# Optimization experiments

Hardware: AMD Instinct MI355X
Metric: run time of the kernel (lower is better)

The kernel has to match this reference:

```python
"""Hybrid post-norm (DeepNorm) decoder layer with parallel head groups.

One layer = one mixer sub-layer. A single combined input projection of the
shared normalised stream feeds two parallel head groups:
  A) causal Conformer convolution module (GLU -> depthwise conv width 31 ->
     channel LayerNorm -> swish), Mamba-style SiLU-gated;
  B) chunked causal spatial-gating MLP (gMLP SGU, chunks of 128 positions,
     per-head masked lower-triangular 128x128 W_s), Mamba-style SiLU-gated.
Group outputs are concatenated and passed through one output projection; the
residual update is x <- LayerNorm(alpha*x + mix). A per-layer input embedding
p[i] is then projected to D_MODEL, gated by sigmoid of the stream and added.

Inputs:  x (BATCH, SEQ, D_MODEL), p (DEPTH, BATCH, SEQ, 256), weights stacked
         over DEPTH.
Output:  (BATCH, SEQ, D_MODEL)
"""
import jax, jax.numpy as jnp
from jax import lax

D_MODEL = 1024
BATCH = 2
SEQ = 8192
DEPTH = 1

D_PLE = 256
D_MIX = D_MODEL
D_CONV = D_MIX // 2
D_SGU = D_MIX - D_CONV
CONV_WIDTH = 31
N_SGU_HEADS = 8
SGU_HEAD_DIM = D_SGU // N_SGU_HEADS
CHUNK = 128
LN_EPS = 1e-5
ALPHA = (2 * DEPTH) ** 0.25
BETA = (8 * DEPTH) ** -0.25
D_IN = 3 * D_CONV + 3 * D_SGU


def _layer_norm(x, g, b):
    xf = x.astype(jnp.float32)
    mu = jnp.mean(xf, axis=-1, keepdims=True)
    var = jnp.mean(jnp.square(xf - mu), axis=-1, keepdims=True)
    y = (xf - mu) * lax.rsqrt(var + LN_EPS)
    return (y * g.astype(jnp.float32) + b.astype(jnp.float32)).astype(x.dtype)


def _causal_depthwise_conv(a, w, b):
    out = lax.conv_general_dilated(
        a, w[:, None, :].astype(a.dtype),
        window_strides=(1,),
        padding=[(CONV_WIDTH - 1, 0)],
        dimension_numbers=("NWC", "WIO", "NWC"),
        feature_group_count=a.shape[-1])
    return out + b


def _conformer_conv_branch(a_val, a_gate, a_z, conv_w, conv_b, ln_g, ln_b):
    a = a_val * jax.nn.sigmoid(a_gate)
    a = _causal_depthwise_conv(a, conv_w, conv_b)
    a = jax.nn.silu(_layer_norm(a, ln_g, ln_b))
    return a * jax.nn.silu(a_z)


def _chunked_sgu_branch(b_u, b_v, b_z, ln_g, ln_b, w_s, b_s):
    bsz, seq, _ = b_u.shape
    u = jax.nn.gelu(b_u, approximate=False)
    v = _layer_norm(jax.nn.gelu(b_v, approximate=False), ln_g, ln_b)
    vh = v.reshape(bsz, seq // CHUNK, CHUNK, N_SGU_HEADS, SGU_HEAD_DIM)
    mask = jnp.tril(jnp.ones((CHUNK, CHUNK), dtype=bool))
    w = jnp.where(mask[None], w_s, jnp.zeros((), w_s.dtype))
    sv = jnp.einsum("hts,bcshd->bcthd", w, vh)
    sv = sv + jnp.transpose(b_s)[None, None, :, :, None]
    sv = sv.reshape(bsz, seq, D_SGU)
    return (u * sv) * jax.nn.silu(b_z)


def setup_inputs(seed: int = 0) -> dict:
    key = jax.random.key(seed)
    ks = jax.random.split(key, 20)
    f32 = jnp.float32
    nrm = lambda k, shape, s: jax.random.normal(k, shape, f32) * s
    return {
        "x": nrm(ks[0], (BATCH, SEQ, D_MODEL), 1.0),
        "p": nrm(ks[1], (DEPTH, BATCH, SEQ, D_PLE), 1.0),
        "ln_emb_g": 1.0 + nrm(ks[2], (D_MODEL,), 0.02),
        "ln_emb_b": nrm(ks[3], (D_MODEL,), 0.02),
        "w_in": nrm(ks[4], (DEPTH, D_MODEL, D_IN), D_MODEL ** -0.5),
        "conv_w": nrm(ks[5], (DEPTH, CONV_WIDTH, D_CONV), CONV_WIDTH ** -0.5),
        "conv_b": nrm(ks[6], (DEPTH, D_CONV), 0.02),
        "conv_ln_g": 1.0 + nrm(ks[7], (DEPTH, D_CONV), 0.02),
        "conv_ln_b": nrm(ks[8], (DEPTH, D_CONV), 0.02),
        "sgu_ln_g": 1.0 + nrm(ks[9], (DEPTH, D_SGU), 0.02),
        "sgu_ln_b": nrm(ks[10], (DEPTH, D_SGU), 0.02),
        "w_s": nrm(ks[11], (DEPTH, N_SGU_HEADS, CHUNK, CHUNK), CHUNK ** -0.5),
        "b_s": 1.0 + nrm(ks[12], (DEPTH, N_SGU_HEADS, CHUNK), 0.02),
        "w_out": nrm(ks[13], (DEPTH, D_MIX, D_MODEL), BETA * D_MIX ** -0.5),
        "post_ln_g": 1.0 + nrm(ks[14], (DEPTH, D_MODEL), 0.02),
        "post_ln_b": nrm(ks[15], (DEPTH, D_MODEL), 0.02),
        "w_ple": nrm(ks[16], (DEPTH, D_PLE, D_MODEL), D_PLE ** -0.5),
        "w_ple_gate": nrm(ks[17], (DEPTH, D_MODEL, D_MODEL), D_MODEL ** -0.5),
        "b_ple_gate": nrm(ks[18], (DEPTH, D_MODEL), 0.02),
    }


def reference(x, p, ln_emb_g, ln_emb_b, w_in, conv_w, conv_b, conv_ln_g, conv_ln_b,
              sgu_ln_g, sgu_ln_b, w_s, b_s, w_out, post_ln_g, post_ln_b,
              w_ple, w_ple_gate, b_ple_gate):
    splits = [D_CONV, 2 * D_CONV, 3 * D_CONV, 3 * D_CONV + D_SGU, 3 * D_CONV + 2 * D_SGU]
    h = _layer_norm(x, ln_emb_g, ln_emb_b)
    for i in range(DEPTH):
        proj = jnp.einsum("bsd,de->bse", h, w_in[i])
        a_val, a_gate, a_z, b_u, b_v, b_z = jnp.split(proj, splits, axis=-1)
        y_a = _conformer_conv_branch(a_val, a_gate, a_z, conv_w[i], conv_b[i],
                                     conv_ln_g[i], conv_ln_b[i])
        y_b = _chunked_sgu_branch(b_u, b_v, b_z, sgu_ln_g[i], sgu_ln_b[i], w_s[i], b_s[i])
        y = jnp.concatenate([y_a, y_b], axis=-1)
        mix = jnp.einsum("bse,ed->bsd", y, w_out[i])
        h = _layer_norm(ALPHA * h + mix, post_ln_g[i], post_ln_b[i])
        pe = jnp.einsum("bsk,kd->bsd", p[i], w_ple[i])
        gate = jax.nn.sigmoid(jnp.einsum("bsd,de->bse", h, w_ple_gate[i]) + b_ple_gate[i])
        h = h + gate * pe
    return h
```

## Files before the change

kernel.hip:

```cpp
#include <hip/hip_runtime.h>
#include <hip/hip_cooperative_groups.h>
#include <cstdio>
#include <cstdint>
namespace cg = cooperative_groups;
namespace pg8 {
#define PG8_LAS __attribute__((address_space(3)))
typedef unsigned short bf16_t;
typedef short bf16x8 __attribute__((ext_vector_type(8)));
typedef float f32x4 __attribute__((ext_vector_type(4)));
typedef unsigned u32x4 __attribute__((ext_vector_type(4)));
constexpr int BM = 256, BK = 64, HALF = 128, HTB = HALF * BK * 2  , STAGE_BYTES = 8 * HTB, NXCD = 8, WGM = 8;

__host__ __device__ __forceinline__ int lds_byte(int r, int c) { const int st = (r >> 4) * 2 + (c >> 5), rr = r & 15, cc = c & 31, ob = rr * 64 + cc * 2; return st * 1024 + (ob ^ (((ob >> 9) & 1) << 5)); }
__host__ __device__ __forceinline__ void stage_rc(int b, int& R, int& C) { const int st = b / 1024, sb = b % 1024, swz = sb ^ (((sb >> 9) & 1) << 5); R = (st >> 1) * 16 + swz / 64; C = (st & 1) * 32 + (swz % 64) / 2; }
__host__ __device__ __forceinline__ int perm32(int rho) { const int n = rho >> 4, i = rho & 15; return 8 * (i >> 2) + 4 * n + (i & 3); }

struct Unit { int pm, pn; };
struct Gemm { const bf16_t* A; const bf16_t* Bt; int M, N, K; };

struct StaticOrder {
    int nM, nN, nwg, G, c;
    __host__ __device__ void init(int M, int N, int G_, int c_) { nM = M / BM; nN = N / BM; nwg = nM * nN; G = G_; c = c_; }
    __host__ __device__ bool next(int i, Unit& u) const {
        const long L = (long)i * G + c; if (L >= nwg) return false;
// ... 6 lines not shown
};

__device__ __forceinline__ unsigned cvt_pk_bf16(float lo, float hi) { unsigned r; asm volatile("v_cvt_pk_bf16_f32 %0, %1, %2" : "=v"(r) : "v"(lo), "v"(hi)); return r; }
typedef float f32x2 __attribute__((ext_vector_type(2)));
__device__ __forceinline__ f32x2 gelu_pk(f32x2 v) {
    const f32x2 av = __builtin_elementwise_abs(v), d = av * 0.2316418882f + 1.0f;
    f32x2 t; t.x = __builtin_amdgcn_rcpf(d.x); t.y = __builtin_amdgcn_rcpf(d.y);
    f32x2 q = t * 0.5307027145f + (-0.7265760135f); q = q * t + 0.7107068705f; q = q * t + (-0.142248368f); q = q * t + 0.127414796f; q = q * t;
    const f32x2 s = (v * v) * (-0.72134752044f);
    f32x2 e; e.x = __builtin_amdgcn_exp2f(s.x); e.y = __builtin_amdgcn_exp2f(s.y);
    const f32x2 m = v * (q * e), r = v - m;
    f32x2 o; o.x = v.x < 0.f ? m.x : r.x; o.y = v.y < 0.f ? m.y : r.y; return o;
}

template <int ACT  > struct EpiBf16 {
    static constexpr bool PERM = true, AFTER_DRAIN = false; static_assert(ACT == 0 || ACT == 1, "EpiBf16: ACT is 0 (none) or 1 (gelu_pk)");
    bf16_t* O; int ldc; const float* bias; int split_cols; size_t split_stride; float scale0;
    __device__ __forceinline__ void operator()(const f32x4 (&acc)[2][2][4][2], const Unit& u, int wr, int wc, int fr, int fq) const {
        const int row0 = u.pm * BM + wr * 64 + fr; int colt = u.pn * BM; bf16_t* base = O;
        float sc = 1.f; if (split_cols) { const int t = colt / split_cols; base += (size_t)t * split_stride; colt -= t * split_cols; if (t == 0) sc = scale0; }
        const int col0 = colt + wc * 32 + 8 * fq, bcol0 = u.pn * BM + wc * 32 + 8 * fq;
        f32x4 bv[2][2];
#pragma unroll
        for (int bj = 0; bj < 2; ++bj)
#pragma unroll
            for (int n = 0; n < 2; ++n) bv[bj][n] = bias ? *(const f32x4*)(bias + bcol0 + bj * HALF + 4 * n) : (f32x4){0.f, 0.f, 0.f, 0.f};
#pragma unroll
        for (int ai = 0; ai < 2; ++ai)
#pragma unroll
            for (int m = 0; m < 4; ++m) { bf16_t* rowp = base + (size_t)(row0 + ai * HALF + m * 16) * ldc + col0;
#pragma unroll
                for (int bj = 0; bj < 2; ++bj) { f32x4 v0 = acc[ai][bj][m][0] + bv[bj][0], v1 = acc[ai][bj][m][1] + bv[bj][1];
                    if (ACT == 1) { f32x2 a = gelu_pk((f32x2){v0[0], v0[1]}), b = gelu_pk((f32x2){v0[2], v0[3]}), c = gelu_pk((f32x2){v1[0], v1[1]}), d = gelu_pk((f32x2){v1[2], v1[3]});
                        v0 = (f32x4){a.x, a.y, b.x, b.y}; v1 = (f32x4){c.x, c.y, d.x, d.y}; }
                    v0 = v0 * sc; v1 = v1 * sc; u32x4 w; w.x = cvt_pk_bf16(v0[0], v0[1]); w.y = cvt_pk_bf16(v0[2], v0[3]); w.z = cvt_pk_bf16(v1[0], v1[1]); w.w = cvt_pk_bf16(v1[2], v1[3]);
                    *(u32x4*)(rowp + bj * HALF) = w; } }
    }
};
__device__ __forceinline__ float sigm(float x) { return __builtin_amdgcn_rcpf(1.0f + __builtin_amdgcn_exp2f(-1.44269504089f * x)); }
__device__ __forceinline__ f32x4 sigm4(f32x4 v) { return (f32x4){sigm(v[0]), sigm(v[1]), sigm(v[2]), sigm(v[3])}; }
__device__ __forceinline__ f32x4 gelu4(f32x4 v) { const f32x2 a = gelu_pk((f32x2){v[0], v[1]}), b = gelu_pk((f32x2){v[2], v[3]}); return (f32x4){a.x, a.y, b.x, b.y}; }
__device__ __forceinline__ u32x4 pack8(f32x4 v0, f32x4 v1) { u32x4 w; w.x = cvt_pk_bf16(v0[0], v0[1]); w.y = cvt_pk_bf16(v0[2], v0[3]); w.z = cvt_pk_bf16(v1[0], v1[1]); w.w = cvt_pk_bf16(v1[2], v1[3]); return w; }
__device__ __forceinline__ f32x4 unpk_lo(u32x4 w) { return (f32x4){__uint_as_float(w.x << 16), __uint_as_float(w.x & 0xffff0000u), __uint_as_float(w.y << 16), __uint_as_float(w.y & 0xffff0000u)}; }
__device__ __forceinline__ f32x4 unpk_hi(u32x4 w) { return (f32x4){__uint_as_float(w.z << 16), __uint_as_float(w.z & 0xffff0000u), __uint_as_float(w.w << 16), __uint_as_float(w.w & 0xffff0000u)}; }

struct EpiP1 {
    static constexpr bool PERM = true, AFTER_DRAIN = false;
    bf16_t *Ab, *SZ, *UG, *GV;
    __device__ __forceinline__ void operator()(const f32x4 (&acc)[2][2][4][2], const Unit& u, int wr, int wc, int fr, int fq) const {
        const int row0 = u.pm * BM + wr * 64 + fr, pn = u.pn, cl = wc * 32 + 8 * fq;
        if (pn < 4 || (pn >= 6 && pn < 10)) {
            const bool glu = pn < 4; bf16_t* base = glu ? Ab : UG; const int colt = 128 * (glu ? pn : pn - 6) + cl;
#pragma unroll
            for (int ai = 0; ai < 2; ++ai)
#pragma unroll
                for (int m = 0; m < 4; ++m) { bf16_t* rowp = base + (size_t)(row0 + ai * HALF + m * 16) * 512 + colt;
                    const f32x4 v0 = acc[ai][0][m][0], v1 = acc[ai][0][m][1], g0 = acc[ai][1][m][0], g1 = acc[ai][1][m][1];
                    f32x4 o0, o1;
                    if (glu) { o0 = v0 * sigm4(g0); o1 = v1 * sigm4(g1); }
                    else { o0 = gelu4(v0) * (g0 * sigm4(g0)); o1 = gelu4(v1) * (g1 * sigm4(g1)); }
                    *(u32x4*)rowp = pack8(o0, o1); }
        } else {
            const bool sil = pn < 6; bf16_t* base = sil ? SZ : GV; const int colt = 256 * (sil ? pn - 4 : pn - 10) + cl;
#pragma unroll
            for (int ai = 0; ai < 2; ++ai)
#pragma unroll
                for (int m = 0; m < 4; ++m) { bf16_t* rowp = base + (size_t)(row0 + ai * HALF + m * 16) * 512 + colt;
#pragma unroll
                    for (int bj = 0; bj < 2; ++bj) { const f32x4 v0 = acc[ai][bj][m][0], v1 = acc[ai][bj][m][1]; f32x4 o0, o1;
                        if (sil) { o0 = v0 * sigm4(v0); o1 = v1 * sigm4(v1); } else { o0 = gelu4(v0); o1 = gelu4(v1); }
                        *(u32x4*)(rowp + bj * HALF) = pack8(o0, o1); } }
        }
    }
};

struct EpiP3 {
    static constexpr bool PERM = true, AFTER_DRAIN = true;
    const bf16_t* H; bf16_t* RB; float* statsP; float alpha;
    __device__ __forceinline__ void fused(f32x4 (&acc)[2][2][4][2], const Unit& u, int wr, int wc, int fr, int fq, PG8_LAS unsigned char* lds, int wid, int lane) const {
        PG8_LAS f32x2* P = (PG8_LAS f32x2*)lds;
        const int col0 = u.pn * BM + wc * 32 + 8 * fq;
#pragma unroll
        for (int ai = 0; ai < 2; ++ai)
#pragma unroll
            for (int m = 0; m < 4; ++m) { const int r = ai * HALF + wr * 64 + m * 16 + fr; const size_t off = (size_t)(u.pm * BM + r) * 1024 + col0; float s1 = 0.f, s2 = 0.f;
#pragma unroll
                for (int bj = 0; bj < 2; ++bj) { const u32x4 hh = *(const u32x4*)(H + off + bj * HALF);
                    const f32x4 v0 = acc[ai][bj][m][0] + alpha * unpk_lo(hh), v1 = acc[ai][bj][m][1] + alpha * unpk_hi(hh);
                    *(u32x4*)(RB + off + bj * HALF) = pack8(v0, v1);
                    s1 += (v0[0] + v0[1]) + (v0[2] + v0[3]) + (v1[0] + v1[1]) + (v1[2] + v1[3]);
                    s2 += (v0[0] * v0[0] + v0[1] * v0[1]) + (v0[2] * v0[2] + v0[3] * v0[3]) + (v1[0] * v1[0] + v1[1] * v1[1]) + (v1[2] * v1[2] + v1[3] * v1[3]); }
                s1 += __shfl_xor(s1, 16); s1 += __shfl_xor(s1, 32); s2 += __shfl_xor(s2, 16); s2 += __shfl_xor(s2, 32);
                if (fq == 0) P[r * 4 + wc] = (f32x2){s1, s2}; }
        __syncthreads();
        const int tid = wid * 64 + lane;
        if (tid < 256) { const f32x2 a = P[tid * 4 + 0], b = P[tid * 4 + 1], c = P[tid * 4 + 2], d = P[tid * 4 + 3];
            *(f32x2*)(statsP + (size_t)(u.pm * BM + tid) * 8 + u.pn * 2) = (f32x2){(a.x + b.x) + (c.x + d.x), (a.y + b.y) + (c.y + d.y)}; }
    }
};

struct EpiP4 {
    static constexpr bool PERM = true, AFTER_DRAIN = true;
    const bf16_t* RB; const bf16_t* PE; const float* statsP; const float* cp1; const float* cp2; const float* bgate; const float* g; const float* b; float* out; float eps;
    __device__ __forceinline__ void fused(f32x4 (&acc)[2][2][4][2], const Unit& u, int wr, int wc, int fr, int fq, PG8_LAS unsigned char* lds, int wid, int lane) const {
        PG8_LAS float* C = (PG8_LAS float*)lds;
        PG8_LAS f32x2* T = (PG8_LAS f32x2*)(lds + 2048);
        const int tid = wid * 64 + lane;
        { const int col = tid & 255, which = tid >> 8; const float* cp = cp1 + which * (16 * 1024); float s = 0.f;
#pragma unroll
          for (int kb = 0; kb < 16; ++kb) s += cp[kb * 1024 + u.pn * BM + col];
          if (which) s += bgate[u.pn * BM + col];
          C[which * 256 + col] = s; }
        if (tid < 256) { const float* sp = statsP + (size_t)(u.pm * BM + tid) * 8; const f32x4 a = *(const f32x4*)sp, bq = *(const f32x4*)(sp + 4);
            const float s1 = (a[0] + a[2]) + (bq[0] + bq[2]), s2 = (a[1] + a[3]) + (bq[1] + bq[3]);
            const float mu = s1 * (1.0f / 1024.0f); float var = s2 * (1.0f / 1024.0f) - mu * mu; var = var < 0.f ? 0.f : var;
            T[tid] = (f32x2){mu, 1.0f / sqrtf(var + eps)}; }
        __syncthreads();
#pragma unroll
        for (int bj = 0; bj < 2; ++bj) {
            const int cl = wc * 32 + 8 * fq + bj * HALF, gc = u.pn * BM + cl;
            const f32x4 c1a = *(const PG8_LAS f32x4*)(C + cl), c1b = *(const PG8_LAS f32x4*)(C + cl + 4), c2a = *(const PG8_LAS f32x4*)(C + 256 + cl), c2b = *(const PG8_LAS f32x4*)(C + 256 + cl + 4);
            const f32x4 ga = *(const f32x4*)(g + gc), gb = *(const f32x4*)(g + gc + 4), ba = *(const f32x4*)(b + gc), bb = *(const f32x4*)(b + gc + 4);
#pragma unroll
            for (int ai = 0; ai < 2; ++ai)
#pragma unroll
                for (int m = 0; m < 4; ++m) { const int r = ai * HALF + wr * 64 + m * 16 + fr; const f32x2 sr = T[r]; const size_t off = (size_t)(u.pm * BM + r) * 1024 + gc;
                    const u32x4 rw = *(const u32x4*)(RB + off); const f32x4 r0 = unpk_lo(rw), r1 = unpk_hi(rw); const u32x4 pw = *(const u32x4*)(PE + off);
                    const f32x4 p0 = unpk_lo(pw), p1 = unpk_hi(pw);
                    const f32x4 gp0 = (acc[ai][bj][m][0] - sr.x * c1a) * sr.y + c2a, gp1 = (acc[ai][bj][m][1] - sr.x * c1b) * sr.y + c2b;
                    const f32x4 h0 = (r0 - sr.x) * sr.y * ga + ba, h1 = (r1 - sr.x) * sr.y * gb + bb;
                    *(f32x4*)(out + off) = h0 + sigm4(gp0) * p0; *(f32x4*)(out + off + 4) = h1 + sigm4(gp1) * p1; }
        }
    }
};

template <class Epi, class Sched, bool ALIGN_EPI = false, bool SP2 = false>
__device__ __forceinline__ void gemm_phase(PG8_LAS unsigned char* lds, const Gemm g, const Sched& S, const Epi& E) {
    int tid_ = threadIdx.x; asm volatile("" : "+v"(tid_));
    const int tid = tid_, wid = __builtin_amdgcn_readfirstlane(tid >> 6), lane = tid & 63, wr = wid >> 2, wc = wid & 3, fr = lane & 15, fq = lane >> 4;
    const int K = g.K, nt = K / BK;
    unsigned voffA[2], voffB[2];
#pragma unroll
    for (int i = 0; i < 2; ++i) { int R, C; stage_rc(tid * 16 + i * 8192, R, C); const int Rb = Epi::PERM ? ((R & ~31) + perm32(R & 31)) : R;
        voffA[i] = (unsigned)(R * K + C) * 2u; voffB[i] = (unsigned)(Rb * K + C) * 2u; }
    const size_t kstep = (size_t)(BK * 2);
    const size_t hstep = (size_t)HALF * K * 2;
    const size_t tstep = 2 * hstep;
    const unsigned ldsw = (unsigned)wid * 1024u;
    const int aoff = lds_byte(wr * 64 + fr, fq * 8), boff = lds_byte(wc * 32 + fr, fq * 8);
#define PG8_SA(b, h) (((b) * 2 + (h)) * HTB)
// ... 61 lines not shown
            PG8_LDA(At, 0, 1); PG8_STAGE(PG8_SA(0, 0), a2, voffA);
            PG8_BAR; PG8_WAIT_L(0); PG8_MMA(1, 0, At, B0); PG8_BAR; PG8_SCHED;
            PG8_STAGE(PG8_SB(0, 1), b2 + hstep, voffB);
            PG8_WAIT_V(6); PG8_BAR; PG8_MMA(1, 1, At, B1); PG8_BAR;
            PG8_LDB(B0, 1, 0); PG8_SCHED; PG8_LDA(At, 1, 0); PG8_STAGE(PG8_SA(0, 1), a2 + hstep, voffA);
            PG8_WAIT_L(8); PG8_BAR; PG8_WAIT_L(0); PG8_MMA(0, 0, At, B0); PG8_BAR; PG8_SCHED;
            PG8_LDB(B1, 1, 1); PG8_STAGE(PG8_SB(1, 0), b3, voffB);
            PG8_BAR; PG8_WAIT_L(0); PG8_MMA(0, 1, At, B1); PG8_BAR;
            PG8_LDA(At, 1, 1); PG8_STAGE(PG8_SA(1, 0), a3, voffA);
            PG8_BAR; PG8_WAIT_L(0); PG8_MMA(1, 0, At, B0); PG8_BAR; PG8_SCHED;
            PG8_STAGE(PG8_SB(1, 1), b3 + hstep, voffB);
            PG8_WAIT_V(6); PG8_BAR; PG8_MMA(1, 1, At, B1); PG8_BAR;
            }
        }
        if constexpr (ALIGN_EPI) { if (wr == 0) PG8_BAR; }
        if constexpr (!Epi::AFTER_DRAIN) { E(acc, cur, wr, wc, fr, fq); S.done(cur); }
        if (!has_next) break;
#pragma unroll
        for (int a = 0; a < 2; ++a)
#pragma unroll
            for (int b = 0; b < 2; ++b)
#pragma unroll
                for (int m = 0; m < 4; ++m)
#pragma unroll
                    for (int n = 0; n < 2; ++n) acc[a][b][m][n] = (f32x4){0.f, 0.f, 0.f, 0.f};
        cur = nxt; cA = nA; cB = nB; ++ui;
        if constexpr (ALIGN_EPI) { if (wr == 1) PG8_BAR; }
    }
    PG8_WAIT_V(0);
    if constexpr (!ALIGN_EPI) { if (wr == 0) PG8_BAR; }
    PG8_BAR;
    if constexpr (Epi::AFTER_DRAIN) { E.fused(acc, cur, wr, wc, fr, fq, lds, wid, lane); S.done(cur); }
#undef PG8_SA
#undef PG8_SB
#undef PG8_STAGE
#undef PG8_LDA
#undef PG8_LDB
#undef PG8_MMA
#undef PG8_WAIT_V
#undef PG8_WAIT_L
#undef PG8_BAR
#undef PG8_SCHED
}
}
#ifndef REP_SGU
#define REP_SGU 1
#endif
// ... 32 lines not shown

constexpr int NWAVES = 8, NTHR = 512;
constexpr int M = 16384, D = 1024, DIN = 3072, DPLE = 256, DC = 512, SEQ = 8192, CHUNK = 128, NHEAD = 8, CW = 31;
constexpr float LN_EPS = 1e-5f, ALPHA = 1.189207115002721f;
constexpr size_t MiB = 1u << 20;
constexpr size_t WS_CP1 = 0, WS_CP2 = 64 * 1024, WS_STATSP = 128 * 1024;
constexpr size_t WS_WSB = 1 * MiB;
constexpr size_t WS_WIN = 2 * MiB, WS_WOUT = 8 * MiB, WS_WG = 10 * MiB, WS_WPLE = 12 * MiB;
constexpr size_t WS_H = 16 * MiB, WS_PB = 48 * MiB, WS_PE = 56 * MiB, WS_Y = 88 * MiB, WS_RB = 120 * MiB;
constexpr size_t WS_AB = 152 * MiB, WS_SZ = 168 * MiB, WS_UG = 184 * MiB, WS_GV = 200 * MiB;
constexpr size_t WS_R = 152 * MiB;
constexpr size_t WS_END = 216 * MiB;
constexpr int LDS_BYTES = 147456;

__device__ __forceinline__ unsigned f2bf(float f) { unsigned u = __builtin_bit_cast(unsigned, f); return (u + 0x7fffu + ((u >> 16) & 1u)) >> 16; }
__device__ __forceinline__ unsigned pk2(float lo, float hi) { return f2bf(lo) | (f2bf(hi) << 16); }
__device__ __forceinline__ float bf_lo(unsigned u) { return __uint_as_float(u << 16); }
__device__ __forceinline__ float bf_hi(unsigned u) { return __uint_as_float(u & 0xffff0000u); }
__device__ __forceinline__ float wave_sum(float v) {
#pragma unroll
    for (int o = 1; o < 64; o <<= 1) v += __shfl_xor(v, o);
    return v;
}
__device__ __forceinline__ float sigm_f(float x) { return __builtin_amdgcn_rcpf(1.0f + __builtin_amdgcn_exp2f(-1.44269504089f * x)); }

#define GAS __attribute__((address_space(1)))
constexpr size_t WS_BAR = 768 * 1024, BAR_ZERO_BYTES = 16384;
constexpr int MISC_OFF = LDS_BYTES - 128;
#define XB_TMO      128
#define XB_XCNT(j)  (256  + 64 * (j))
#define XB_XSUB(j)  (1280 + 64 * (j))
#define XB_XGEN(j)  (2304 + 64 * (j))
#define XB_TOP      3328
#define XB_TOPGEN   3392
#define XCD_BAR_WORDS 3456
#define XB_SPIN_CAP (1u << 18)

// ... 82 lines not shown
        *(v4u*)(WT + (size_t)(drow + n) * K + k0 + 8 * c) = o; }
    if (GATE) { const int n = lane & 31, half = lane >> 5; float s1 = 0.f, s2 = 0.f;
#pragma unroll 8
        for (int kk = 0; kk < 32; ++kk) { const int k = 32 * half + kk; const float w = scr[k * 33 + n]; s1 += g[k0 + k] * w; s2 += b[k0 + k] * w; }
        s1 += __shfl_xor(s1, 32); s2 += __shfl_xor(s2, 32);
        if (lane < 32) { cp1[(k0 >> 6) * N + n0 + n] = s1; cp2[(k0 >> 6) * N + n0 + n] = s2; } }
    LDS_WAIT(); asm volatile("" ::: "memory");
}

__device__ __forceinline__ void p0_prologue(const Args& a, LAS unsigned char* lds, int wave, int lane) {
    unsigned char* ws = a.ws;
    LAS float* scr = (LAS float*)(lds + wave * 16384);
    const int gw = blockIdx.x * NWAVES + wave, NGW = gridDim.x * NWAVES;
    constexpr int I_IN = (D / 64) * (DIN / 32), I_OUT = (D / 64) * (D / 32), I_G = I_OUT, I_PLE = (DPLE / 64) * (D / 32);
    constexpr int NITEMS = I_IN + I_OUT + I_G + I_PLE;
    for (int it = gw; it < NITEMS; it += NGW) {
        int r = it;
        if (r < I_IN) { const int nblk = DIN / 32, kb = r / nblk, nb = r % nblk; tr_item<false>(a.in[4], D, DIN, (bf16*)(ws + WS_WIN), win_map(32 * nb), scr, 64 * kb, 32 * nb, lane, nullptr, nullptr, nullptr, nullptr); continue; } r -= I_IN;
        if (r < I_OUT) { const int nblk = D / 32, kb = r / nblk, nb = r % nblk; tr_item<false>(a.in[13], D, D, (bf16*)(ws + WS_WOUT), 32 * nb, scr, 64 * kb, 32 * nb, lane, nullptr, nullptr, nullptr, nullptr); continue; } r -= I_OUT;
        if (r < I_G) { const int nblk = D / 32, kb = r / nblk, nb = r % nblk; tr_item<true>(a.in[17], D, D, (bf16*)(ws + WS_WG), 32 * nb, scr, 64 * kb, 32 * nb, lane, a.in[14], a.in[15], (float*)(ws + WS_CP1), (float*)(ws + WS_CP2)); continue; } r -= I_G;
        { const int nblk = D / 32, kb = r / nblk, nb = r % nblk; tr_item<false>(a.in[16], DPLE, D, (bf16*)(ws + WS_WPLE), 32 * nb, scr, 64 * kb, 32 * nb, lane, nullptr, nullptr, nullptr, nullptr); }
    }
    {
        const float* x = a.in[0]; bf16* H = (bf16*)(ws + WS_H);
        f32x4 gg[4], bb[4];
#pragma unroll
        for (int j = 0; j < 4; ++j) { gg[j] = *(const f32x4*)(a.in[2] + 4 * lane + 256 * j); bb[j] = *(const f32x4*)(a.in[3] + 4 * lane + 256 * j); }
        for (int m = gw; m < M; m += 2 * NGW) {
            const int m2 = m + NGW; const bool has2 = m2 < M;
            const f32x4* xr = (const f32x4*)(x + (size_t)m * D) + lane; const f32x4* xr2 = (const f32x4*)(x + (size_t)(has2 ? m2 : m) * D) + lane;
            f32x4 v[4], u[4]; float s = 0.f, t = 0.f;
#pragma unroll
            for (int j = 0; j < 4; ++j) v[j] = xr[64 * j];
#pragma unroll
            for (int j = 0; j < 4; ++j) u[j] = xr2[64 * j];
#pragma unroll
            for (int j = 0; j < 4; ++j) { s += (v[j][0] + v[j][1]) + (v[j][2] + v[j][3]); t += (u[j][0] + u[j][1]) + (u[j][2] + u[j][3]); }
            const float mean = wave_sum(s) * (1.f / D), mean2 = wave_sum(t) * (1.f / D); float s2 = 0.f, t2 = 0.f;
#pragma unroll
            for (int j = 0; j < 4; ++j) { v[j] = v[j] - mean; s2 += (v[j][0] * v[j][0] + v[j][1] * v[j][1]) + (v[j][2] * v[j][2] + v[j][3] * v[j][3]);
                                          u[j] = u[j] - mean2; t2 += (u[j][0] * u[j][0] + u[j][1] * u[j][1]) + (u[j][2] * u[j][2] + u[j][3] * u[j][3]); }
            const float rstd = 1.f / sqrtf(wave_sum(s2) * (1.f / D) + LN_EPS), rstd2 = 1.f / sqrtf(wave_sum(t2) * (1.f / D) + LN_EPS);
            v2u* o8 = (v2u*)(H + (size_t)m * D) + lane;
#pragma unroll
            for (int j = 0; j < 4; ++j) { const f32x4 y = v[j] * rstd * gg[j] + bb[j]; o8[64 * j] = (v2u){pk2(y[0], y[1]), pk2(y[2], y[3])}; }
            if (has2) { v2u* o9 = (v2u*)(H + (size_t)m2 * D) + lane;
#pragma unroll
                for (int j = 0; j < 4; ++j) { const f32x4 y = u[j] * rstd2 * gg[j] + bb[j]; o9[64 * j] = (v2u){pk2(y[0], y[1]), pk2(y[2], y[3])}; } }
        }
    }
    {
        const float* p = a.in[1]; bf16* Pb = (bf16*)(ws + WS_PB);
        const int gt = blockIdx.x * NTHR + threadIdx.x, NGT = gridDim.x * NTHR;
        for (int i = gt; i < M * DPLE / 8; i += NGT) { const f32x4 a0 = *(const f32x4*)(p + (size_t)i * 8), a1 = *(const f32x4*)(p + (size_t)i * 8 + 4);
            *(v4u*)(Pb + (size_t)i * 8) = (v4u){pk2(a0[0], a0[1]), pk2(a0[2], a0[3]), pk2(a1[0], a1[1]), pk2(a1[2], a1[3])}; }
        const float* wsrc = a.in[11]; bf16* Wsb = (bf16*)(ws + WS_WSB);
        for (int i = gt; i < NHEAD * CHUNK * CHUNK / 8; i += NGT) { const int t = (i >> 4) & 127, s0 = (i & 15) * 8;
            const f32x4 a0 = *(const f32x4*)(wsrc + (size_t)i * 8), a1 = *(const f32x4*)(wsrc + (size_t)i * 8 + 4);
            float e[8] = {a0[0], a0[1], a0[2], a0[3], a1[0], a1[1], a1[2], a1[3]};
#pragma unroll
            for (int k = 0; k < 8; ++k) e[k] = (s0 + k <= t) ? e[k] : 0.f;
            *(v4u*)(Wsb + (size_t)i * 8) = (v4u){pk2(e[0], e[1]), pk2(e[2], e[3]), pk2(e[4], e[5]), pk2(e[6], e[7])}; }
    }
}

template <int J> struct ConvStep {
    static __device__ __forceinline__ void run(f32x2 (&acc)[16], const f32x2 (&w)[CW], const LAS unsigned char* p) {
        const unsigned d = *(const LAS unsigned*)(p + J * 1024); const f32x2 v = (f32x2){bf_lo(d), bf_hi(d)};
#pragma unroll
        for (int k = 0; k < CW; ++k) { const int t = J - k; if (t >= 0 && t < 16) acc[t] += w[k] * v; }
        ConvStep<J + 1>::run(acc, w, p);
    }
};
template <> struct ConvStep<46> { static __device__ __forceinline__ void run(f32x2 (&)[16], const f32x2 (&)[CW], const LAS unsigned char*) {} };
__device__ __forceinline__ void conv_item(LAS unsigned char* lds, int it, const bf16* Ab, const bf16* SZ, bf16* Y, const f32x2 (&w)[CW], f32x2 cb,
                                          const float* lng, const float* lnb, int tid, int wave, int lane) {
    const int m0 = it * 32, t0 = m0 & (SEQ - 1);
    LAS unsigned char* in = lds; LAS float* outt = (LAS float*)(lds + 65536);
    {
        v4u v[8];
#pragma unroll
        for (int i = 0; i < 8; ++i) { const int q = tid + i * NTHR, row = q >> 6, c16 = q & 63; v[i] = (v4u){0u, 0u, 0u, 0u};
            if (q < 62 * 64 && t0 - 30 + row >= 0) v[i] = *(const v4u*)(Ab + (size_t)(m0 - 30 + row) * DC + c16 * 8); }
#pragma unroll
        for (int i = 0; i < 8; ++i) { const int q = tid + i * NTHR, row = q >> 6, c16 = q & 63; if (q < 62 * 64) *(LAS v4u*)(in + row * 1024 + c16 * 16) = v[i]; }
    }
    __syncthreads();
    const int cp = tid & 255, rh = tid >> 8;
    f32x2 acc[16];
#pragma unroll
    for (int t = 0; t < 16; ++t) acc[t] = (f32x2){0.f, 0.f};
    ConvStep<0>::run(acc, w, in + (16 * rh) * 1024 + cp * 4);
#pragma unroll
    for (int t = 0; t < 16; ++t) *(LAS f32x2*)(outt + (16 * rh + t) * DC + 2 * cp) = acc[t] + cb;
    __syncthreads();
    {
        f32x4 gg[2], bb[2]; v2u zz[4][2];
#pragma unroll
        for (int j = 0; j < 2; ++j) { const int c = 4 * lane + 256 * j; gg[j] = *(const f32x4*)(lng + c); bb[j] = *(const f32x4*)(lnb + c);
#pragma unroll
            for (int rr = 0; rr < 4; ++rr) zz[rr][j] = *(const v2u*)(SZ + (size_t)(m0 + 4 * wave + rr) * DC + c); }
#pragma unroll
        for (int rr = 0; rr < 4; ++rr) { const int row = 4 * wave + rr; const size_t m = (size_t)(m0 + row);
            f32x4 v[2]; float s = 0.f;
#pragma unroll
            for (int j = 0; j < 2; ++j) { v[j] = *(const LAS f32x4*)(outt + row * DC + 4 * lane + 256 * j); s += (v[j][0] + v[j][1]) + (v[j][2] + v[j][3]); }
            const float mean = wave_sum(s) * (1.f / DC); float s2 = 0.f;
#pragma unroll
            for (int j = 0; j < 2; ++j) { v[j] = v[j] - mean; s2 += (v[j][0] * v[j][0] + v[j][1] * v[j][1]) + (v[j][2] * v[j][2] + v[j][3] * v[j][3]); }
            const float rstd = 1.f / sqrtf(wave_sum(s2) * (1.f / DC) + LN_EPS);
#pragma unroll
            for (int j = 0; j < 2; ++j) { const int c = 4 * lane + 256 * j;
                f32x4 y = v[j] * rstd * gg[j] + bb[j];
                y = (f32x4){y[0] * sigm_f(y[0]), y[1] * sigm_f(y[1]), y[2] * sigm_f(y[2]), y[3] * sigm_f(y[3])};
                y = y * (f32x4){bf_lo(zz[rr][j].x), bf_hi(zz[rr][j].x), bf_lo(zz[rr][j].y), bf_hi(zz[rr][j].y)};
                *(v2u*)(Y + m * D + c) = (v2u){pk2(y[0], y[1]), pk2(y[2], y[3])}; } }
// ... 57 lines not shown
                acc[tb][1] = __builtin_amdgcn_mfma_f32_16x16x32_bf16(vf[1][ks], wf[n], acc[tb][1], 0, 0, 0); ++n; }
#pragma unroll
        for (int tb = 0; tb < 8; ++tb) { const int t = 16 * tb + fr; const size_t m = (size_t)(m0 + t);
#pragma unroll
            for (int nb = 0; nb < 2; ++nb) { const int col = 256 * hh + dbase + 16 * nb + 4 * q; const v2u ug = ugv[tb][nb];
                const f32x4 o = (acc[tb][nb] + biasv[tb]) * (f32x4){bf_lo(ug.x), bf_hi(ug.x), bf_lo(ug.y), bf_hi(ug.y)};
                *(v2u*)(Y + m * D + DC + col) = (v2u){pk2(o[0], o[1]), pk2(o[2], o[3])}; } }
    }
    __syncthreads();
}

__device__ __forceinline__ void p2_mixer(const Args& a, LAS unsigned char* lds, int tid, int wave, int lane) {
    unsigned char* ws = a.ws;
    const bf16* Ab = (const bf16*)(ws + WS_AB); const bf16* SZ = (const bf16*)(ws + WS_SZ); const bf16* UG = (const bf16*)(ws + WS_UG); const bf16* GV = (const bf16*)(ws + WS_GV);
    bf16* Y = (bf16*)(ws + WS_Y);
    for (int rep = 0; rep < REP_SGU; ++rep)
    for (int it = blockIdx.x; it < M / CHUNK * 2; it += gridDim.x)
        sgu_item(lds, it, GV, UG, (const bf16*)(ws + WS_WSB), a.in[12], a.in[9], a.in[10], Y, tid, wave, lane);
    {
        const int cp = tid & 255;
        f32x2 w[CW];
#pragma unroll
        for (int k = 0; k < CW; ++k) w[k] = *(const f32x2*)(a.in[5] + k * DC + 2 * cp);
        const f32x2 cb = *(const f32x2*)(a.in[6] + 2 * cp);
        for (int rep = 0; rep < REP_CONV; ++rep)
        for (int it = blockIdx.x; it < M / 32; it += gridDim.x)
            conv_item(lds, it, Ab, SZ, Y, w, cb, a.in[7], a.in[8], tid, wave, lane);
    }
}

__global__ void __launch_bounds__(NTHR, 2) fwd_megakernel(Args a) {
    extern __shared__ __attribute__((aligned(16))) unsigned char lds_raw[];
    LAS unsigned char* lds = (LAS unsigned char*)lds_raw;
    cg::grid_group grid = cg::this_grid();
#define FRESH_IDS int tid = threadIdx.x; asm volatile("" : "+v"(tid)); const int lane = tid & 63, wave = __builtin_amdgcn_readfirstlane(tid >> 6); (void)lane; (void)wave;
    unsigned char* ws = a.ws;
    const int G = gridDim.x;
    if (threadIdx.x < 32) ((LAS unsigned*)(lds + MISC_OFF))[threadIdx.x] = 0u;
    __syncthreads();
    const XcdBarrier bar = xcd_barrier_post((unsigned*)(ws + WS_BAR), (volatile LAS unsigned*)(lds + MISC_OFF));
    if (ws == nullptr) grid.sync();
#define GRID_BAR() xcd_barrier(bar)
// ... 20 lines not shown
    }
#endif
    }
#endif
    GRID_BAR();

#ifndef NO_P2
    for (int rep = 0; rep < REP_P2; ++rep) { FRESH_IDS p2_mixer(a, lds, tid, wave, lane); }
#endif
    GRID_BAR();

#ifndef NO_P3
    for (int rep = 0; rep < REP_P3; ++rep)
    {
        pg8::Gemm g{(const bf16*)(ws + WS_Y), (const bf16*)(ws + WS_WOUT), M, D, D}; pg8::StaticOrder S; S.init(M, D, G, (int)blockIdx.x);
        pg8::EpiP3 E{(const bf16*)(ws + WS_H), (bf16*)(ws + WS_RB), (float*)(ws + WS_STATSP), ALPHA};
        pg8::gemm_phase<pg8::EpiP3, pg8::StaticOrder, false, PG8_SP2>(lds, g, S, E);
    }
#endif
    GRID_BAR();

#ifndef NO_P4
    for (int rep = 0; rep < REP_P4; ++rep)
    {
        pg8::Gemm g{(const bf16*)(ws + WS_RB), (const bf16*)(ws + WS_WG), M, D, D}; pg8::StaticOrder S; S.init(M, D, G, (int)blockIdx.x);
        pg8::EpiP4 E{(const bf16*)(ws + WS_RB), (const bf16*)(ws + WS_PE), (const float*)(ws + WS_STATSP), (const float*)(ws + WS_CP1), (const float*)(ws + WS_CP2), a.in[18], a.in[14], a.in[15], a.out, LN_EPS};
        pg8::gemm_phase<pg8::EpiP4, pg8::StaticOrder, false, PG8_SP2>(lds, g, S, E);
    }
#endif
}
// ... 22 lines not shown
```

Measured before the change: 331.0 us.

## Prefetch epilogue loads, pipeline conv tiles, XCD-local scheduling, DPP wave reductions

Several independent changes land together. The P3 and P4 epilogues now issue their residual and embedding loads ahead of use, and the conv mixer prefetches the next tile's input into registers while computing the current one. The LayerNorm prologue batches eight rows of x per wave, and both it and the SGU/conv work loops map work to blocks so each XCD handles a contiguous slice. wave_sum switches from shuffle-xor to DPP plus readlane, pk2 uses the hardware bf16 pack instruction, and the fp32-to-bf16 conversion of p is batched. The extra register pressure may lower occupancy, and the added REP and PROBE macros exist only for profiling.

```diff
diff --git a/kernel.hip b/kernel.hip
--- a/kernel.hip
+++ b/kernel.hip
@@ -44,7 +44,7 @@
 }
 
 template <int ACT  > struct EpiBf16 {
-    static constexpr bool PERM = true, AFTER_DRAIN = false; static_assert(ACT == 0 || ACT == 1, "EpiBf16: ACT is 0 (none) or 1 (gelu_pk)");
+    static constexpr bool PERM = true, AFTER_DRAIN = false; static constexpr int REP = 1; static_assert(ACT == 0 || ACT == 1, "EpiBf16: ACT is 0 (none) or 1 (gelu_pk)");
     bf16_t* O; int ldc; const float* bias; int split_cols; size_t split_stride; float scale0;
     __device__ __forceinline__ void operator()(const f32x4 (&acc)[2][2][4][2], const Unit& u, int wr, int wc, int fr, int fq) const {
         const int row0 = u.pm * BM + wr * 64 + fr; int colt = u.pn * BM; bf16_t* base = O;
@@ -67,6 +67,15 @@
                     *(u32x4*)(rowp + bj * HALF) = w; } }
     }
 };
+#ifndef REP_E1
+#define REP_E1 1
+#endif
+#ifndef REP_E3
+#define REP_E3 1
+#endif
+#ifndef REP_E4
+#define REP_E4 1
+#endif
 __device__ __forceinline__ float sigm(float x) { return __builtin_amdgcn_rcpf(1.0f + __builtin_amdgcn_exp2f(-1.44269504089f * x)); }
 __device__ __forceinline__ f32x4 sigm4(f32x4 v) { return (f32x4){sigm(v[0]), sigm(v[1]), sigm(v[2]), sigm(v[3])}; }
 __device__ __forceinline__ f32x4 gelu4(f32x4 v) { const f32x2 a = gelu_pk((f32x2){v[0], v[1]}), b = gelu_pk((f32x2){v[2], v[3]}); return (f32x4){a.x, a.y, b.x, b.y}; }
@@ -75,7 +84,7 @@
 __device__ __forceinline__ f32x4 unpk_hi(u32x4 w) { return (f32x4){__uint_as_float(w.z << 16), __uint_as_float(w.z & 0xffff0000u), __uint_as_float(w.w << 16), __uint_as_float(w.w & 0xffff0000u)}; }
 
 struct EpiP1 {
-    static constexpr bool PERM = true, AFTER_DRAIN = false;
+    static constexpr bool PERM = true, AFTER_DRAIN = false; static constexpr int REP = REP_E1;
     bf16_t *Ab, *SZ, *UG, *GV;
     __device__ __forceinline__ void operator()(const f32x4 (&acc)[2][2][4][2], const Unit& u, int wr, int wc, int fr, int fq) const {
         const int row0 = u.pm * BM + wr * 64 + fr, pn = u.pn, cl = wc * 32 + 8 * fq;
@@ -105,17 +114,26 @@
 };
 
 struct EpiP3 {
-    static constexpr bool PERM = true, AFTER_DRAIN = true;
+    static constexpr bool PERM = true, AFTER_DRAIN = true; static constexpr int REP = REP_E3;
     const bf16_t* H; bf16_t* RB; float* statsP; float alpha;
     __device__ __forceinline__ void fused(f32x4 (&acc)[2][2][4][2], const Unit& u, int wr, int wc, int fr, int fq, PG8_LAS unsigned char* lds, int wid, int lane) const {
         PG8_LAS f32x2* P = (PG8_LAS f32x2*)lds;
         const int col0 = u.pn * BM + wc * 32 + 8 * fq;
+        const size_t off0 = (size_t)(u.pm * BM + wr * 64 + fr) * 1024 + col0;
+        u32x4 hv[2][4][2];
 #pragma unroll
         for (int ai = 0; ai < 2; ++ai)
 #pragma unroll
-            for (int m = 0; m < 4; ++m) { const int r = ai * HALF + wr * 64 + m * 16 + fr; const size_t off = (size_t)(u.pm * BM + r) * 1024 + col0; float s1 = 0.f, s2 = 0.f;
-#pragma unroll
-                for (int bj = 0; bj < 2; ++bj) { const u32x4 hh = *(const u32x4*)(H + off + bj * HALF);
+            for (int m = 0; m < 4; ++m)
+#pragma unroll
+                for (int bj = 0; bj < 2; ++bj) hv[ai][m][bj] = *(const u32x4*)(H + off0 + (size_t)(ai * HALF + m * 16) * 1024 + bj * HALF);
+        asm volatile("" ::: "memory");
+#pragma unroll
+        for (int ai = 0; ai < 2; ++ai)
+#pragma unroll
+            for (int m = 0; m < 4; ++m) { const int r = ai * HALF + wr * 64 + m * 16 + fr; const size_t off = off0 + (size_t)(ai * HALF + m * 16) * 1024; float s1 = 0.f, s2 = 0.f;
+#pragma unroll
+                for (int bj = 0; bj < 2; ++bj) { const u32x4 hh = hv[ai][m][bj];
                     const f32x4 v0 = acc[ai][bj][m][0] + alpha * unpk_lo(hh), v1 = acc[ai][bj][m][1] + alpha * unpk_hi(hh);
                     *(u32x4*)(RB + off + bj * HALF) = pack8(v0, v1);
                     s1 += (v0[0] + v0[1]) + (v0[2] + v0[3]) + (v1[0] + v1[1]) + (v1[2] + v1[3]);
@@ -130,12 +148,17 @@
 };
 
 struct EpiP4 {
-    static constexpr bool PERM = true, AFTER_DRAIN = true;
+    static constexpr bool PERM = true, AFTER_DRAIN = true; static constexpr int REP = REP_E4;
     const bf16_t* RB; const bf16_t* PE; const float* statsP; const float* cp1; const float* cp2; const float* bgate; const float* g; const float* b; float* out; float eps;
     __device__ __forceinline__ void fused(f32x4 (&acc)[2][2][4][2], const Unit& u, int wr, int wc, int fr, int fq, PG8_LAS unsigned char* lds, int wid, int lane) const {
         PG8_LAS float* C = (PG8_LAS float*)lds;
         PG8_LAS f32x2* T = (PG8_LAS f32x2*)(lds + 2048);
         const int tid = wid * 64 + lane;
+        const size_t off0 = (size_t)(u.pm * BM + wr * 64 + fr) * 1024 + u.pn * BM + wc * 32 + 8 * fq;
+        u32x4 rw[2][2], pw[2][2];
+#define P4_LOAD(s) do { _Pragma("unroll") for (int mm = 0; mm < 2; ++mm) { const size_t o_ = off0 + (size_t)((((s) >> 1) & 1) * HALF + (((s) & 1) * 2 + mm) * 16) * 1024 + ((s) >> 2) * HALF; \
+            rw[(s) & 1][mm] = *(const u32x4*)(RB + o_); pw[(s) & 1][mm] = *(const u32x4*)(PE + o_); } } while (0)
+        P4_LOAD(0);
         { const int col = tid & 255, which = tid >> 8; const float* cp = cp1 + which * (16 * 1024); float s = 0.f;
 #pragma unroll
           for (int kb = 0; kb < 16; ++kb) s += cp[kb * 1024 + u.pn * BM + col];
@@ -152,18 +175,27 @@
             const f32x4 c1a = *(const PG8_LAS f32x4*)(C + cl), c1b = *(const PG8_LAS f32x4*)(C + cl + 4), c2a = *(const PG8_LAS f32x4*)(C + 256 + cl), c2b = *(const PG8_LAS f32x4*)(C + 256 + cl + 4);
             const f32x4 ga = *(const f32x4*)(g + gc), gb = *(const f32x4*)(g + gc + 4), ba = *(const f32x4*)(b + gc), bb = *(const f32x4*)(b + gc + 4);
 #pragma unroll
-            for (int ai = 0; ai < 2; ++ai)
-#pragma unroll
-                for (int m = 0; m < 4; ++m) { const int r = ai * HALF + wr * 64 + m * 16 + fr; const f32x2 sr = T[r]; const size_t off = (size_t)(u.pm * BM + r) * 1024 + gc;
-                    const u32x4 rw = *(const u32x4*)(RB + off); const f32x4 r0 = unpk_lo(rw), r1 = unpk_hi(rw); const u32x4 pw = *(const u32x4*)(PE + off);
-                    const f32x4 p0 = unpk_lo(pw), p1 = unpk_hi(pw);
+            for (int s4 = 0; s4 < 4; ++s4) {
+                const int s = bj * 4 + s4, ai = s4 >> 1, mh = s4 & 1;
+                if (s + 1 < 8) P4_LOAD(s + 1);
+                asm volatile("" ::: "memory");
+#pragma unroll
+                for (int mm = 0; mm < 2; ++mm) { const int m = 2 * mh + mm, r = ai * HALF + wr * 64 + m * 16 + fr; const f32x2 sr = T[r]; const size_t off = off0 + (size_t)(ai * HALF + m * 16) * 1024 + bj * HALF;
+                    const f32x4 r0 = unpk_lo(rw[s & 1][mm]), r1 = unpk_hi(rw[s & 1][mm]), p0 = unpk_lo(pw[s & 1][mm]), p1 = unpk_hi(pw[s & 1][mm]);
                     const f32x4 gp0 = (acc[ai][bj][m][0] - sr.x * c1a) * sr.y + c2a, gp1 = (acc[ai][bj][m][1] - sr.x * c1b) * sr.y + c2b;
                     const f32x4 h0 = (r0 - sr.x) * sr.y * ga + ba, h1 = (r1 - sr.x) * sr.y * gb + bb;
                     *(f32x4*)(out + off) = h0 + sigm4(gp0) * p0; *(f32x4*)(out + off + 4) = h1 + sigm4(gp1) * p1; }
+            }
         }
+#undef P4_LOAD
     }
 };
 
+
+struct EpiNone {
+    static constexpr bool PERM = true, AFTER_DRAIN = false; static constexpr int REP = 1;
+    __device__ __forceinline__ void operator()(const f32x4 (&acc)[2][2][4][2], const Unit& u, int wr, int wc, int fr, int fq) const { asm volatile("" :: "v"(acc[0][0][0][0]), "v"(acc[1][1][3][1])); }
+};
 template <class Epi, class Sched, bool ALIGN_EPI = false, bool SP2 = false>
 __device__ __forceinline__ void gemm_phase(PG8_LAS unsigned char* lds, const Gemm g, const Sched& S, const Epi& E) {
     int tid_ = threadIdx.x; asm volatile("" : "+v"(tid_));
@@ -255,7 +287,7 @@
             }
         }
         if constexpr (ALIGN_EPI) { if (wr == 0) PG8_BAR; }
-        if constexpr (!Epi::AFTER_DRAIN) { E(acc, cur, wr, wc, fr, fq); S.done(cur); }
+        if constexpr (!Epi::AFTER_DRAIN) { E(acc, cur, wr, wc, fr, fq); if constexpr (Epi::REP > 1) { asm volatile("" ::: "memory"); E(acc, cur, wr, wc, fr, fq); } S.done(cur); }
         if (!has_next) break;
 #pragma unroll
         for (int a = 0; a < 2; ++a)
@@ -271,7 +303,7 @@
     PG8_WAIT_V(0);
     if constexpr (!ALIGN_EPI) { if (wr == 0) PG8_BAR; }
     PG8_BAR;
-    if constexpr (Epi::AFTER_DRAIN) { E.fused(acc, cur, wr, wc, fr, fq, lds, wid, lane); S.done(cur); }
+    if constexpr (Epi::AFTER_DRAIN) { E.fused(acc, cur, wr, wc, fr, fq, lds, wid, lane); if constexpr (Epi::REP > 1) { __syncthreads(); E.fused(acc, cur, wr, wc, fr, fq, lds, wid, lane); } S.done(cur); }
 #undef PG8_SA
 #undef PG8_SB
 #undef PG8_STAGE
@@ -334,13 +366,21 @@
 constexpr int LDS_BYTES = 147456;
 
 __device__ __forceinline__ unsigned f2bf(float f) { unsigned u = __builtin_bit_cast(unsigned, f); return (u + 0x7fffu + ((u >> 16) & 1u)) >> 16; }
-__device__ __forceinline__ unsigned pk2(float lo, float hi) { return f2bf(lo) | (f2bf(hi) << 16); }
+__device__ __forceinline__ unsigned pk2(float lo, float hi) { unsigned r; asm volatile("v_cvt_pk_bf16_f32 %0, %1, %2" : "=v"(r) : "v"(lo), "v"(hi)); return r; }
 __device__ __forceinline__ float bf_lo(unsigned u) { return __uint_as_float(u << 16); }
 __device__ __forceinline__ float bf_hi(unsigned u) { return __uint_as_float(u & 0xffff0000u); }
+template <int CTRL> __device__ __forceinline__ float dpp_addc(float v) {
+    return v + __builtin_bit_cast(float, __builtin_amdgcn_update_dpp(0, __builtin_bit_cast(int, v), CTRL, 0xF, 0xF, true));
+}
 __device__ __forceinline__ float wave_sum(float v) {
-#pragma unroll
-    for (int o = 1; o < 64; o <<= 1) v += __shfl_xor(v, o);
-    return v;
+    v = dpp_addc<0xB1>(v);
+    v = dpp_addc<0x4E>(v);
+    v = dpp_addc<0x141>(v);
+    v = dpp_addc<0x140>(v);
+    const int vi = __builtin_bit_cast(int, v);
+    const float r0 = __builtin_bit_cast(float, __builtin_amdgcn_readlane(vi, 0)), r1 = __builtin_bit_cast(float, __builtin_amdgcn_readlane(vi, 16)),
+                r2 = __builtin_bit_cast(float, __builtin_amdgcn_readlane(vi, 32)), r3 = __builtin_bit_cast(float, __builtin_amdgcn_readlane(vi, 48));
+    return (r0 + r1) + (r2 + r3);
 }
 __device__ __forceinline__ float sigm_f(float x) { return __builtin_amdgcn_rcpf(1.0f + __builtin_amdgcn_exp2f(-1.44269504089f * x)); }
 
@@ -453,6 +493,14 @@
     const int gw = blockIdx.x * NWAVES + wave, NGW = gridDim.x * NWAVES;
     constexpr int I_IN = (D / 64) * (DIN / 32), I_OUT = (D / 64) * (D / 32), I_G = I_OUT, I_PLE = (DPLE / 64) * (D / 32);
     constexpr int NITEMS = I_IN + I_OUT + I_G + I_PLE;
+    const float* x = a.in[0]; bf16* H = (bf16*)(ws + WS_H);
+    f32x4 xv[8][4];
+    const bool xl = (gridDim.x % 8 == 0) && (M / 8) % (int)gridDim.x == 0;
+    const int rbase = xl ? (int)(blockIdx.x % 8) * (M / 8) + (int)(blockIdx.x / 8) * NWAVES + wave : gw, rstep = xl ? (int)gridDim.x : NGW, rend = xl ? (int)(blockIdx.x % 8 + 1) * (M / 8) : M;
+#pragma unroll
+    for (int r = 0; r < 8; ++r) { const int mr = rbase + r * rstep; const f32x4* xr = (const f32x4*)(x + (size_t)(mr < rend ? mr : rbase) * D) + lane;
+#pragma unroll
+        for (int j = 0; j < 4; ++j) xv[r][j] = xr[64 * j]; }
     for (int it = gw; it < NITEMS; it += NGW) {
         int r = it;
         if (r < I_IN) { const int nblk = DIN / 32, kb = r / nblk, nb = r % nblk; tr_item<false>(a.in[4], D, DIN, (bf16*)(ws + WS_WIN), win_map(32 * nb), scr, 64 * kb, 32 * nb, lane, nullptr, nullptr, nullptr, nullptr); continue; } r -= I_IN;
@@ -461,38 +509,40 @@
         { const int nblk = D / 32, kb = r / nblk, nb = r % nblk; tr_item<false>(a.in[16], DPLE, D, (bf16*)(ws + WS_WPLE), 32 * nb, scr, 64 * kb, 32 * nb, lane, nullptr, nullptr, nullptr, nullptr); }
     }
     {
-        const float* x = a.in[0]; bf16* H = (bf16*)(ws + WS_H);
         f32x4 gg[4], bb[4];
 #pragma unroll
         for (int j = 0; j < 4; ++j) { gg[j] = *(const f32x4*)(a.in[2] + 4 * lane + 256 * j); bb[j] = *(const f32x4*)(a.in[3] + 4 * lane + 256 * j); }
-        for (int m = gw; m < M; m += 2 * NGW) {
-            const int m2 = m + NGW; const bool has2 = m2 < M;
-            const f32x4* xr = (const f32x4*)(x + (size_t)m * D) + lane; const f32x4* xr2 = (const f32x4*)(x + (size_t)(has2 ? m2 : m) * D) + lane;
-            f32x4 v[4], u[4]; float s = 0.f, t = 0.f;
-#pragma unroll
-            for (int j = 0; j < 4; ++j) v[j] = xr[64 * j];
-#pragma unroll
-            for (int j = 0; j < 4; ++j) u[j] = xr2[64 * j];
-#pragma unroll
-            for (int j = 0; j < 4; ++j) { s += (v[j][0] + v[j][1]) + (v[j][2] + v[j][3]); t += (u[j][0] + u[j][1]) + (u[j][2] + u[j][3]); }
-            const float mean = wave_sum(s) * (1.f / D), mean2 = wave_sum(t) * (1.f / D); float s2 = 0.f, t2 = 0.f;
-#pragma unroll
-            for (int j = 0; j < 4; ++j) { v[j] = v[j] - mean; s2 += (v[j][0] * v[j][0] + v[j][1] * v[j][1]) + (v[j][2] * v[j][2] + v[j][3] * v[j][3]);
-                                          u[j] = u[j] - mean2; t2 += (u[j][0] * u[j][0] + u[j][1] * u[j][1]) + (u[j][2] * u[j][2] + u[j][3] * u[j][3]); }
-            const float rstd = 1.f / sqrtf(wave_sum(s2) * (1.f / D) + LN_EPS), rstd2 = 1.f / sqrtf(wave_sum(t2) * (1.f / D) + LN_EPS);
-            v2u* o8 = (v2u*)(H + (size_t)m * D) + lane;
-#pragma unroll
-            for (int j = 0; j < 4; ++j) { const f32x4 y = v[j] * rstd * gg[j] + bb[j]; o8[64 * j] = (v2u){pk2(y[0], y[1]), pk2(y[2], y[3])}; }
-            if (has2) { v2u* o9 = (v2u*)(H + (size_t)m2 * D) + lane;
-#pragma unroll
-                for (int j = 0; j < 4; ++j) { const f32x4 y = u[j] * rstd2 * gg[j] + bb[j]; o9[64 * j] = (v2u){pk2(y[0], y[1]), pk2(y[2], y[3])}; } }
+        for (int m = rbase; m < rend; m += 8 * rstep) {
+            if (m != rbase) {
+#pragma unroll
+                for (int r = 0; r < 8; ++r) { const int mr = m + r * rstep; const f32x4* xr = (const f32x4*)(x + (size_t)(mr < rend ? mr : m) * D) + lane;
+#pragma unroll
+                    for (int j = 0; j < 4; ++j) xv[r][j] = xr[64 * j]; }
+            }
+#pragma unroll
+            for (int r = 0; r < 8; ++r) { float s = 0.f;
+#pragma unroll
+                for (int j = 0; j < 4; ++j) s += (xv[r][j][0] + xv[r][j][1]) + (xv[r][j][2] + xv[r][j][3]);
+                const float mean = wave_sum(s) * (1.f / D); float s2 = 0.f;
+#pragma unroll
+                for (int j = 0; j < 4; ++j) { xv[r][j] = xv[r][j] - mean; s2 += (xv[r][j][0] * xv[r][j][0] + xv[r][j][1] * xv[r][j][1]) + (xv[r][j][2] * xv[r][j][2] + xv[r][j][3] * xv[r][j][3]); }
+                const float rstd = 1.f / sqrtf(wave_sum(s2) * (1.f / D) + LN_EPS);
+                if (m + r * rstep < rend) { v2u* o8 = (v2u*)(H + (size_t)(m + r * rstep) * D) + lane;
+#pragma unroll
+                    for (int j = 0; j < 4; ++j) { const f32x4 y = xv[r][j] * rstd * gg[j] + bb[j]; o8[64 * j] = (v2u){pk2(y[0], y[1]), pk2(y[2], y[3])}; } } }
         }
     }
     {
         const float* p = a.in[1]; bf16* Pb = (bf16*)(ws + WS_PB);
         const int gt = blockIdx.x * NTHR + threadIdx.x, NGT = gridDim.x * NTHR;
-        for (int i = gt; i < M * DPLE / 8; i += NGT) { const f32x4 a0 = *(const f32x4*)(p + (size_t)i * 8), a1 = *(const f32x4*)(p + (size_t)i * 8 + 4);
-            *(v4u*)(Pb + (size_t)i * 8) = (v4u){pk2(a0[0], a0[1]), pk2(a0[2], a0[3]), pk2(a1[0], a1[1]), pk2(a1[2], a1[3])}; }
+        for (int i0 = gt; i0 < M * DPLE / 8; i0 += 4 * NGT) {
+            f32x4 a0[4], a1[4];
+#pragma unroll
+            for (int r = 0; r < 4; ++r) { const int i = i0 + r * NGT; const bool ok = i < M * DPLE / 8; const size_t o = (size_t)(ok ? i : i0) * 8; a0[r] = *(const f32x4*)(p + o); a1[r] = *(const f32x4*)(p + o + 4); }
+#pragma unroll
+            for (int r = 0; r < 4; ++r) { const int i = i0 + r * NGT; if (i < M * DPLE / 8)
+                *(v4u*)(Pb + (size_t)i * 8) = (v4u){pk2(a0[r][0], a0[r][1]), pk2(a0[r][2], a0[r][3]), pk2(a1[r][0], a1[r][1]), pk2(a1[r][2], a1[r][3])}; }
+        }
         const float* wsrc = a.in[11]; bf16* Wsb = (bf16*)(ws + WS_WSB);
         for (int i = gt; i < NHEAD * CHUNK * CHUNK / 8; i += NGT) { const int t = (i >> 4) & 127, s0 = (i & 15) * 8;
             const f32x4 a0 = *(const f32x4*)(wsrc + (size_t)i * 8), a1 = *(const f32x4*)(wsrc + (size_t)i * 8 + 4);
@@ -512,19 +562,25 @@
     }
 };
 template <> struct ConvStep<46> { static __device__ __forceinline__ void run(f32x2 (&)[16], const f32x2 (&)[CW], const LAS unsigned char*) {} };
-__device__ __forceinline__ void conv_item(LAS unsigned char* lds, int it, const bf16* Ab, const bf16* SZ, bf16* Y, const f32x2 (&w)[CW], f32x2 cb,
+__device__ __forceinline__ void conv_tile_load(v4u (&pf)[8], int it, const bf16* Ab, int tid) {
+    const int m0 = it * 32, t0 = m0 & (SEQ - 1);
+#pragma unroll
+    for (int i = 0; i < 8; ++i) { const int q = tid + i * NTHR, row = q >> 6, c16 = q & 63; pf[i] = (v4u){0u, 0u, 0u, 0u};
+        if (q < 62 * 64 && t0 - 30 + row >= 0) pf[i] = *(const v4u*)(Ab + (size_t)(m0 - 30 + row) * DC + c16 * 8); }
+}
+__device__ __forceinline__ void conv_item(LAS unsigned char* lds, int it, int it_next, v4u (&pf)[8], const bf16* Ab, const bf16* SZ, bf16* Y, const f32x2 (&w)[CW], f32x2 cb,
                                           const float* lng, const float* lnb, int tid, int wave, int lane) {
-    const int m0 = it * 32, t0 = m0 & (SEQ - 1);
+    const int m0 = it * 32;
     LAS unsigned char* in = lds; LAS float* outt = (LAS float*)(lds + 65536);
-    {
-        v4u v[8];
-#pragma unroll
-        for (int i = 0; i < 8; ++i) { const int q = tid + i * NTHR, row = q >> 6, c16 = q & 63; v[i] = (v4u){0u, 0u, 0u, 0u};
-            if (q < 62 * 64 && t0 - 30 + row >= 0) v[i] = *(const v4u*)(Ab + (size_t)(m0 - 30 + row) * DC + c16 * 8); }
-#pragma unroll
-        for (int i = 0; i < 8; ++i) { const int q = tid + i * NTHR, row = q >> 6, c16 = q & 63; if (q < 62 * 64) *(LAS v4u*)(in + row * 1024 + c16 * 16) = v[i]; }
-    }
+#pragma unroll
+    for (int i = 0; i < 8; ++i) { const int q = tid + i * NTHR, row = q >> 6, c16 = q & 63; if (q < 62 * 64) *(LAS v4u*)(in + row * 1024 + c16 * 16) = pf[i]; }
     __syncthreads();
+    if (it_next >= 0) conv_tile_load(pf, it_next, Ab, tid);
+    f32x4 gg[2], bb[2]; v2u zz[4][2];
+#pragma unroll
+    for (int j = 0; j < 2; ++j) { const int c = 4 * lane + 256 * j; gg[j] = *(const f32x4*)(lng + c); bb[j] = *(const f32x4*)(lnb + c);
+#pragma unroll
+        for (int rr = 0; rr < 4; ++rr) zz[rr][j] = *(const v2u*)(SZ + (size_t)(m0 + 4 * wave + rr) * DC + c); }
     const int cp = tid & 255, rh = tid >> 8;
     f32x2 acc[16];
 #pragma unroll
@@ -534,11 +590,6 @@
     for (int t = 0; t < 16; ++t) *(LAS f32x2*)(outt + (16 * rh + t) * DC + 2 * cp) = acc[t] + cb;
     __syncthreads();
     {
-        f32x4 gg[2], bb[2]; v2u zz[4][2];
-#pragma unroll
-        for (int j = 0; j < 2; ++j) { const int c = 4 * lane + 256 * j; gg[j] = *(const f32x4*)(lng + c); bb[j] = *(const f32x4*)(lnb + c);
-#pragma unroll
-            for (int rr = 0; rr < 4; ++rr) zz[rr][j] = *(const v2u*)(SZ + (size_t)(m0 + 4 * wave + rr) * DC + c); }
 #pragma unroll
         for (int rr = 0; rr < 4; ++rr) { const int row = 4 * wave + rr; const size_t m = (size_t)(m0 + row);
             f32x4 v[2]; float s = 0.f;
@@ -626,18 +677,23 @@
     unsigned char* ws = a.ws;
     const bf16* Ab = (const bf16*)(ws + WS_AB); const bf16* SZ = (const bf16*)(ws + WS_SZ); const bf16* UG = (const bf16*)(ws + WS_UG); const bf16* GV = (const bf16*)(ws + WS_GV);
     bf16* Y = (bf16*)(ws + WS_Y);
-    for (int rep = 0; rep < REP_SGU; ++rep)
-    for (int it = blockIdx.x; it < M / CHUNK * 2; it += gridDim.x)
-        sgu_item(lds, it, GV, UG, (const bf16*)(ws + WS_WSB), a.in[12], a.in[9], a.in[10], Y, tid, wave, lane);
+    const bool xl = (gridDim.x % 8 == 0);
+    const int xq = blockIdx.x % 8, lq = blockIdx.x / 8, nl = gridDim.x / 8;
+    for (int j = xl ? lq : (int)blockIdx.x; j < (xl ? M / CHUNK * 2 / 8 : M / CHUNK * 2); j += xl ? nl : (int)gridDim.x) { const int it = xl ? xq * (M / CHUNK * 2 / 8) + j : j;
+        sgu_item(lds, it, GV, UG, (const bf16*)(ws + WS_WSB), a.in[12], a.in[9], a.in[10], Y, tid, wave, lane); }
     {
         const int cp = tid & 255;
         f32x2 w[CW];
 #pragma unroll
         for (int k = 0; k < CW; ++k) w[k] = *(const f32x2*)(a.in[5] + k * DC + 2 * cp);
         const f32x2 cb = *(const f32x2*)(a.in[6] + 2 * cp);
+        v4u pf[8];
+        constexpr int NCI = M / 32, NCIX = NCI / 8;
+        const int first = xl ? xq * NCIX + lq : (int)blockIdx.x, step = xl ? nl : (int)gridDim.x, last = xl ? (xq + 1) * NCIX : NCI;
+        if (first < last) conv_tile_load(pf, first, Ab, tid);
         for (int rep = 0; rep < REP_CONV; ++rep)
-        for (int it = blockIdx.x; it < M / 32; it += gridDim.x)
-            conv_item(lds, it, Ab, SZ, Y, w, cb, a.in[7], a.in[8], tid, wave, lane);
+        for (int it = first; it < last; it += step) { const int nx = it + step < last ? it + step : ((REP_CONV > 1 && rep + 1 < REP_CONV) ? first : -1);
+            conv_item(lds, it, nx, pf, Ab, SZ, Y, w, cb, a.in[7], a.in[8], tid, wave, lane); }
     }
 }
 
@@ -688,6 +744,9 @@
     for (int rep = 0; rep < REP_P3; ++rep)
     {
         pg8::Gemm g{(const bf16*)(ws + WS_Y), (const bf16*)(ws + WS_WOUT), M, D, D}; pg8::StaticOrder S; S.init(M, D, G, (int)blockIdx.x);
+#ifdef PROBE_K3
+        { pg8::EpiNone E0; pg8::gemm_phase<pg8::EpiNone, pg8::StaticOrder, false, PG8_SP2>(lds, g, S, E0); }
+#endif
         pg8::EpiP3 E{(const bf16*)(ws + WS_H), (bf16*)(ws + WS_RB), (float*)(ws + WS_STATSP), ALPHA};
         pg8::gemm_phase<pg8::EpiP3, pg8::StaticOrder, false, PG8_SP2>(lds, g, S, E);
     }
```

Measured after the change: 325.1 us. Within noise of the previous version (-1.8%).
